# Kernel optimization log

Measured on AMD Instinct MI355X. Metric: run time of the kernel, lower is better.

Reference implementation:

```python
"""Two-layer hybrid decoder trunk with parallel head groups (Hymba-style).

Each layer: RMSNorm -> one combined input projection whose columns are split into
(a) a causal multi-scale pooling mixer (PoolFormer-style, 4 channel groups, trailing windows 2/4/8/16)
and (b) causal dilated sliding-window attention (LongNet-style, 3 head groups with (window, dilation)
= (128,1), (512,4), (2048,16), denominator-weighted combination), partial rotary on attention heads;
the head-group outputs are concatenated into one output projection and added to the residual.
Then RMSNorm -> squared-ReLU MLP -> residual add; then a Gemma-3n style per-layer input embedding
(p[i] projected to D_MODEL, times a sigmoid gate of the normalised residual) added to the residual.
Final RMSNorm.

Inputs: x (BATCH, SEQ, D_MODEL) f32, p (DEPTH, BATCH, SEQ, 256) f32, positions (BATCH, SEQ) int32,
plus per-layer stacked weights. Output: (BATCH, SEQ, D_MODEL).
"""
import jax, jax.numpy as jnp
from jax import lax

D_MODEL = 1024
BATCH = 4
SEQ = 8192
DEPTH = 2

HEAD_DIM = 64
POOL_WIDTH = D_MODEL // 4
POOL_WINDOWS = (2, 4, 8, 16)
N_POOL_GROUPS = len(POOL_WINDOWS)
POOL_GC = POOL_WIDTH // N_POOL_GROUPS
ATTN_WIDTH = D_MODEL - POOL_WIDTH
N_ATTN_HEADS = ATTN_WIDTH // HEAD_DIM
DIL_PATTERNS = ((128, 1), (512, 4), (2048, 16))
HEADS_PER_PATTERN = N_ATTN_HEADS // len(DIL_PATTERNS)
ROT_DIM = HEAD_DIM // 4
ROPE_THETA = 500000.0
BLK = 128
D_FF = 4 * D_MODEL
PLE_DIM = 256
EPS = 1e-6


def rmsnorm(x, g):
    xf = x.astype(jnp.float32)
    y = xf * lax.rsqrt(jnp.mean(xf * xf, axis=-1, keepdims=True) + EPS)
    return (y * g.astype(jnp.float32)).astype(x.dtype)


def rotary_tables(positions, dtype):
    inv_freq = ROPE_THETA ** (-jnp.arange(0, ROT_DIM, 2, dtype=jnp.float32) / ROT_DIM)
    ang = positions.astype(jnp.float32)[..., None] * inv_freq
    return jnp.cos(ang)[:, :, None, :].astype(dtype), jnp.sin(ang)[:, :, None, :].astype(dtype)


def apply_partial_rotary(x, cos, sin):
    half = ROT_DIM // 2
    x1 = x[..., :half]
    x2 = x[..., half:ROT_DIM]
    rot = jnp.concatenate([x1 * cos - x2 * sin, x2 * cos + x1 * sin], axis=-1)
    return jnp.concatenate([rot, x[..., ROT_DIM:]], axis=-1)


def pool_mixer(u, w, scale):
    B, S, _ = u.shape
    ug = u.reshape(B, S, N_POOL_GROUPS, POOL_GC).astype(jnp.float32)
    c = lax.cumsum(ug, axis=1)
    c0 = jnp.pad(c, ((0, 0), (1, 0), (0, 0), (0, 0)))
    t = jnp.arange(S, dtype=jnp.int32)
    win = jnp.array(POOL_WINDOWS, dtype=jnp.int32)
    lo = jnp.maximum(t[:, None] + 1 - win[None, :], 0)
    c_lo = jnp.take_along_axis(c0, lo[None, :, :, None], axis=1)
    cnt = (t[:, None] + 1 - lo).astype(jnp.float32)
    y = ((c - c_lo) / cnt[None, :, :, None] - ug).astype(u.dtype)
    y = jnp.einsum('bsgc,gcd->bsgd', y, w).reshape(B, S, POOL_WIDTH)
    return y * scale


def dilated_window_attention(q, k, v, window, dil):
    B, S, H, Dh = q.shape
    steps = window // dil
    L = -(-S // (dil * BLK)) * BLK
    pad = L * dil - S
    nb = L // BLK

    def to_strided(a):
        a = jnp.pad(a, ((0, 0), (0, pad), (0, 0), (0, 0)))
        a = a.reshape(B, L, dil, H, Dh).transpose(0, 2, 1, 3, 4)
        return a.reshape(B, dil, nb, BLK, H, Dh)

    def with_prev(a):
        prev = jnp.pad(a[:, :, :-1], ((0, 0), (0, 0), (1, 0), (0, 0), (0, 0), (0, 0)))
        return jnp.concatenate([prev, a], axis=3)

    qs = to_strided(q)
    kb = with_prev(to_strided(k))
    vb = with_prev(to_strided(v))
    s = jnp.einsum('brnqhd,brnkhd->brnhqk', qs, kb,
                   preferred_element_type=jnp.float32) * (HEAD_DIM ** -0.5)
    qi = jnp.arange(nb)[:, None] * BLK + jnp.arange(BLK)[None, :]
    ki = jnp.arange(nb)[:, None] * BLK - BLK + jnp.arange(2 * BLK)[None, :]
    dist = qi[:, :, None] - ki[:, None, :]
    valid = (dist >= 0) & (dist <= steps) & (ki[:, None, :] >= 0)
    s = jnp.where(valid[None, None, :, None], s, -jnp.inf)
    m = jnp.max(s, axis=-1, keepdims=True)
    e = jnp.exp(s - m)
    l = jnp.sum(e, axis=-1, keepdims=True)
    o = jnp.einsum('brnhqk,brnkhd->brnqhd', e / l, vb.astype(jnp.float32))
    lse = (m + jnp.log(l))[..., 0]
    o = o.reshape(B, dil, L, H, Dh).transpose(0, 2, 1, 3, 4).reshape(B, L * dil, H, Dh)[:, :S]
    lse = lse.transpose(0, 1, 2, 4, 3).reshape(B, dil, L, H).transpose(0, 2, 1, 3)
    lse = lse.reshape(B, L * dil, H)[:, :S]
    return o, lse


def dilated_mixer(q, k, v):
    outs, lses = [], []
    for g, (window, dil) in enumerate(DIL_PATTERNS):
        sl = slice(g * HEADS_PER_PATTERN, (g + 1) * HEADS_PER_PATTERN)
        o, lse = dilated_window_attention(q[:, :, sl], k[:, :, sl], v[:, :, sl], window, dil)
        outs.append(o)
        lses.append(lse)
    wts = jax.nn.softmax(jnp.stack(lses, axis=0), axis=0)
    o = jnp.concatenate([outs[g] * wts[g][..., None] for g in range(len(DIL_PATTERNS))], axis=2)
    B, S = q.shape[0], q.shape[1]
    return o.reshape(B, S, ATTN_WIDTH).astype(q.dtype)


def setup_inputs(seed: int = 0) -> dict:
    key = jax.random.key(seed)
    ks = jax.random.split(key, 16)
    f32 = jnp.float32
    n_in = POOL_WIDTH + 3 * ATTN_WIDTH
    return {
        "x": jax.random.normal(ks[0], (BATCH, SEQ, D_MODEL), f32),
        "p": jax.random.normal(ks[1], (DEPTH, BATCH, SEQ, PLE_DIM), f32),
        "positions": jnp.broadcast_to(jnp.arange(SEQ, dtype=jnp.int32), (BATCH, SEQ)),
        "norm1": 1.0 + 0.02 * jax.random.normal(ks[2], (DEPTH, D_MODEL), f32),
        "w_in": jax.random.normal(ks[3], (DEPTH, D_MODEL, n_in), f32) * D_MODEL ** -0.5,
        "pool_w": jax.random.normal(ks[4], (DEPTH, N_POOL_GROUPS, POOL_GC, POOL_GC), f32) * POOL_GC ** -0.5,
        "pool_scale": 1.0 + 0.02 * jax.random.normal(ks[5], (DEPTH, POOL_WIDTH), f32),
        "w_out": jax.random.normal(ks[6], (DEPTH, POOL_WIDTH + ATTN_WIDTH, D_MODEL), f32) * (POOL_WIDTH + ATTN_WIDTH) ** -0.5,
        "norm2": 1.0 + 0.02 * jax.random.normal(ks[7], (DEPTH, D_MODEL), f32),
        "w_up": jax.random.normal(ks[8], (DEPTH, D_MODEL, D_FF), f32) * D_MODEL ** -0.5,
        "w_down": jax.random.normal(ks[9], (DEPTH, D_FF, D_MODEL), f32) * D_FF ** -0.5,
        "norm3": 1.0 + 0.02 * jax.random.normal(ks[10], (DEPTH, D_MODEL), f32),
        "w_gate": jax.random.normal(ks[11], (DEPTH, D_MODEL, D_MODEL), f32) * D_MODEL ** -0.5,
        "w_ple": jax.random.normal(ks[12], (DEPTH, PLE_DIM, D_MODEL), f32) * PLE_DIM ** -0.5,
        "final_norm": 1.0 + 0.02 * jax.random.normal(ks[13], (D_MODEL,), f32),
    }


def reference(x, p, positions, norm1, w_in, pool_w, pool_scale, w_out, norm2, w_up, w_down,
              norm3, w_gate, w_ple, final_norm):
    B, S, _ = x.shape
    cos, sin = rotary_tables(positions, x.dtype)
    h = x
    for i in range(DEPTH):
        hn = rmsnorm(h, norm1[i])
        z = hn @ w_in[i]
        u = z[..., :POOL_WIDTH]
        q, k, v = jnp.split(z[..., POOL_WIDTH:], 3, axis=-1)
        q = apply_partial_rotary(q.reshape(B, S, N_ATTN_HEADS, HEAD_DIM), cos, sin)
        k = apply_partial_rotary(k.reshape(B, S, N_ATTN_HEADS, HEAD_DIM), cos, sin)
        v = v.reshape(B, S, N_ATTN_HEADS, HEAD_DIM)
        pool_out = pool_mixer(u, pool_w[i], pool_scale[i])
        attn_out = dilated_mixer(q, k, v)
        h = h + jnp.concatenate([pool_out, attn_out], axis=-1) @ w_out[i]
        hn = rmsnorm(h, norm2[i])
        h = h + jnp.square(jax.nn.relu(hn @ w_up[i])) @ w_down[i]
        gate = jax.nn.sigmoid(rmsnorm(h, norm3[i]) @ w_gate[i])
        h = h + gate * (p[i] @ w_ple[i])
    return rmsnorm(h, final_norm)
```

## Files before the change

kernel.hip:

```cpp
#include <hip/hip_runtime.h>
#include <hip/hip_cooperative_groups.h>
#include <cstdio>
#include <cstdint>
namespace cg = cooperative_groups;

#define LAS __attribute__((address_space(3)))
typedef unsigned short bf16_t;
typedef short bf16x8 __attribute__((ext_vector_type(8)));
typedef float f32x4 __attribute__((ext_vector_type(4)));
typedef float f32x16 __attribute__((ext_vector_type(16)));
typedef unsigned u32x4 __attribute__((ext_vector_type(4)));
typedef unsigned u32x2 __attribute__((ext_vector_type(2)));

constexpr int BATCH = 4, SEQ = 8192, DM = 1024, T = BATCH * SEQ, NIN = 2560, FF = 4096, PLE = 256, DEPTH = 2, NH = 12;
constexpr float EPS = 1e-6f;
constexpr int NWAVES = 8, NTHREADS = 512;
constexpr int LDS_BYTES = 135168;

constexpr size_t MiB = 1u << 20;
constexpr size_t WS_ROT = 0;
constexpr size_t WS_SSP = 2 * MiB;
constexpr size_t SSP_STRIDE = 2 * MiB;
constexpr size_t WS_POOLW = 16 * MiB;
constexpr size_t WS_BAR = 16 * MiB + 512 * 1024;
// ... 92 lines not shown
#define PG8_SCHED __builtin_amdgcn_sched_barrier(0)
#define PG8_VOFFB(dst, un) do { const int tid_ = wid * 64 + lane_now(); _Pragma("unroll") for (int _i = 0; _i < 2; ++_i) { int R_, C_; stage_rc(tid_ * 16 + _i * 8192, R_, C_); const int Rb_ = (R_ & ~31) + perm32(R_ & 31); dst[_i] = (unsigned)(S.bmap(un, Rb_) * K + C_) * 2u; } } while (0)
    Unit cur, nxt; int ui = 0;
    if (!S.next(0, cur)) return;
#pragma unroll
    for (int i = 0; i < 2; ++i) { int R, C; stage_rc(tid * 16 + i * 8192, R, C); voffA[i] = (unsigned)(R * K + C) * 2u; }
    PG8_VOFFB(voffB, cur);
    f32x4 acc[2][2][4][2];
#pragma unroll
    for (int a = 0; a < 2; ++a)
#pragma unroll
        for (int b = 0; b < 2; ++b)
#pragma unroll
            for (int m = 0; m < 4; ++m)
#pragma unroll
                for (int n = 0; n < 2; ++n) acc[a][b][m][n] = (f32x4){0.f, 0.f, 0.f, 0.f};
    bf16x8 At[4][2], B0[2][2], B1[2][2];
    const char* cA; const char* cB; S.ptrs(cur, cA, cB);
    PG8_STAGE(PG8_SB(0, 0), cB, voffB); PG8_STAGE(PG8_SB(0, 1), cB + hstepB, voffB); PG8_STAGE(PG8_SA(0, 0), cA, voffA); PG8_STAGE(PG8_SA(0, 1), cA + hstep, voffA);
    E.prep(cur, (LAS float*)(lds + STAGE_BYTES), tid);
    if (wr == 1) PG8_BAR;
    PG8_WAIT_V(2); PG8_BAR;
    PG8_STAGE(PG8_SB(1, 0), cB + kstep, voffB); PG8_STAGE(PG8_SA(1, 0), cA + kstep, voffA); PG8_STAGE(PG8_SB(1, 1), cB + hstepB + kstep, voffB);
    PG8_WAIT_V(6); PG8_BAR;
    for (;;) {
        const bool has_next = S.next(ui + 1, nxt);
        const char* nA = cA; const char* nB = cB;
        if (has_next) S.ptrs(nxt, nA, nB);
        unsigned vb[2]; vb[0] = voffB[0]; vb[1] = voffB[1];
        _Pragma("unroll 1") for (int t = 0; t < nt; t += 2) {
            const bool last = (t == nt - 2);
            const char* a1 = cA + (size_t)(t + 1) * kstep;
            const char* a2 = last ? nA : cA + (size_t)(t + 2) * kstep; const char* b2 = last ? nB : cB + (size_t)(t + 2) * kstep;
            const char* a3 = a2 + kstep; const char* b3 = b2 + kstep;
            if (last && has_next) PG8_VOFFB(vb, nxt);
            PG8_LDB(B0, 0, 0); PG8_LDB(B1, 0, 1); PG8_SCHED; PG8_LDA(At, 0, 0); PG8_STAGE(PG8_SA(1, 1), a1 + hstep, voffA);
            PG8_WAIT_V(8); PG8_WAIT_L(0); PG8_BAR; PG8_MMA(0, 0, At, B0); PG8_MMA(0, 1, At, B1); PG8_BAR; PG8_SCHED;
            PG8_LDA(At, 0, 1); PG8_STAGE(PG8_SB(0, 0), b2, vb); PG8_STAGE(PG8_SB(0, 1), b2 + hstepB, vb); PG8_STAGE(PG8_SA(0, 0), a2, voffA);
            PG8_WAIT_V(8); PG8_WAIT_L(0); PG8_BAR; PG8_MMA(1, 0, At, B0); PG8_MMA(1, 1, At, B1); PG8_BAR; PG8_SCHED;
            PG8_LDB(B0, 1, 0); PG8_LDB(B1, 1, 1); PG8_SCHED; PG8_LDA(At, 1, 0); PG8_STAGE(PG8_SA(0, 1), a2 + hstep, voffA);
            PG8_WAIT_V(8); PG8_WAIT_L(0); PG8_BAR; PG8_MMA(0, 0, At, B0); PG8_MMA(0, 1, At, B1); PG8_BAR; PG8_SCHED;
            PG8_LDA(At, 1, 1); PG8_STAGE(PG8_SB(1, 0), b3, vb); PG8_STAGE(PG8_SB(1, 1), b3 + hstepB, vb); PG8_STAGE(PG8_SA(1, 0), a3, voffA);
            PG8_WAIT_V(8); PG8_WAIT_L(0); PG8_BAR; PG8_MMA(1, 0, At, B0); PG8_MMA(1, 1, At, B1); PG8_BAR; PG8_SCHED;
        }
        if (wr == 0) PG8_BAR;
        f32x4 pf[4];
        if (Epi::HAS_RS && has_next && wid < 4) { const f32x4* p_ = (const f32x4*)(E.ssp + (size_t)(E.rs_row(nxt) + wid * 64 + lane_now()) * 16); pf[0] = p_[0]; pf[1] = p_[1]; pf[2] = p_[2]; pf[3] = p_[3]; }
        else { pf[0] = pf[1] = pf[2] = pf[3] = (f32x4){1.f, 1.f, 1.f, 1.f}; }
        PG8_SCHED;
        { const int ln_e = lane_now(); int fr_e = ln_e & 15, fq_e = ln_e >> 4; asm volatile("" : "+v"(fr_e), "+v"(fq_e));
          E(acc, cur, wr, wc, fr_e, fq_e, (const LAS float*)(lds + STAGE_BYTES + (ui & 1) * 1024)); }
        if (!has_next) break;
        if (Epi::HAS_RS && wid < 4) { const f32x4 a_ = pf[0], b_ = pf[1], c_ = pf[2], d_ = pf[3];
            const float s_ = ((a_[0] + a_[1]) + (a_[2] + a_[3])) + ((b_[0] + b_[1]) + (b_[2] + b_[3])) + ((c_[0] + c_[1]) + (c_[2] + c_[3])) + ((d_[0] + d_[1]) + (d_[2] + d_[3]));
            int t2_ = wid * 64 + lane_now(); asm volatile("" : "+v"(t2_));
            ((LAS float*)(lds + STAGE_BYTES + ((ui + 1) & 1) * 1024))[t2_] = __builtin_amdgcn_rsqf(s_ * (1.0f / DM) + EPS); }
#pragma unroll
        for (int a = 0; a < 2; ++a)
#pragma unroll
            for (int b = 0; b < 2; ++b)
#pragma unroll
                for (int m = 0; m < 4; ++m)
#pragma unroll
                    for (int n = 0; n < 2; ++n) acc[a][b][m][n] = (f32x4){0.f, 0.f, 0.f, 0.f};
        cur = nxt; cA = nA; cB = nB; voffB[0] = vb[0]; voffB[1] = vb[1]; ++ui;
        if (wr == 1) PG8_BAR;
    }
    PG8_WAIT_V(0);
    PG8_BAR;
#undef PG8_SA
#undef PG8_SB
#undef PG8_STAGE
#undef PG8_LDA
#undef PG8_LDB
#undef PG8_MMA
#undef PG8_WAIT_V
#undef PG8_WAIT_L
#undef PG8_BAR
#undef PG8_SCHED
#undef PG8_VOFFB
}

typedef f32x4 Acc[2][2][4][2];
__device__ __forceinline__ u32x4 xchg8(u32x4 v) { u32x4 r;
#pragma unroll
    for (int e = 0; e < 4; ++e) r[e] = (unsigned)__builtin_amdgcn_update_dpp(0, (int)v[e], 0x128, 0xf, 0xf, false);
    return r; }
#define FULL_LINE_STORE(ptr_, ld_, rowbase_, colbase_, o0_, o1_) do { u32x4 dA_, dB_; \
        _Pragma("unroll") for (int e_ = 0; e_ < 4; ++e_) { dA_[e_] = (unsigned)__builtin_amdgcn_update_dpp((int)(o0_)[e_], (int)(o1_)[e_], 0x128, 0xf, 0xc, false); \
                                                          dB_[e_] = (unsigned)__builtin_amdgcn_update_dpp((int)(o1_)[e_], (int)(o0_)[e_], 0x128, 0xf, 0x3, false); } \
        bf16_t* p_ = (ptr_) + (size_t)((rowbase_) + (fr & 7)) * (ld_) + (colbase_) + (fr >> 3) * 32; \
        *(u32x4*)p_ = dA_; *(u32x4*)(p_ + (size_t)8 * (ld_)) = dB_; } while (0)

struct EpiIn {
    const float* ssp; unsigned char* ws;
    static constexpr bool HAS_RS = true;
    __device__ __forceinline__ int rs_row(const Unit& u) const { return (u.kind == 0 ? u.pm : u.pn) * BM; }
    __device__ __forceinline__ void prep(const Unit& u, LAS float* rsl, int tid) const { if (tid < 256) rsl[tid] = row_rs(ssp, rs_row(u) + tid); }
    __device__ __forceinline__ void operator()(const Acc& acc, const Unit& u, int wr, int wc, int fr, int fq, const LAS float* rsl) const {
        const float* rot = (const float*)(ws + WS_ROT); bf16_t* U = (bf16_t*)(ws + WS_BIG + BIG_U); bf16_t* Q = (bf16_t*)(ws + WS_BIG + BIG_Q); bf16_t* Kb = (bf16_t*)(ws + WS_BIG + BIG_K); bf16_t* VT = (bf16_t*)(ws + WS_BIG + BIG_VT);
        if (u.kind == 0) {
            const int pn = u.pn;
#pragma unroll
            for (int ai = 0; ai < 2; ++ai)
#pragma unroll
                for (int m = 0; m < 4; ++m) {
                    const int row = u.pm * BM + ai * HALF + wr * 64 + m * 16 + fr;
                    const float rs = rsl[ai * HALF + wr * 64 + m * 16 + fr];
                    if (pn == 0) {
#pragma unroll
                        for (int bj = 0; bj < 2; ++bj) { const int gp = bj * 2 + (wc >> 1), ks = (wc & 1) * 2 + (fq >> 1), hfq = fq & 1;
                            *(u32x4*)(U + ((size_t)(((row >> 5) * 4 + gp) * 4 + ks) * 2 + hfq) * 256 + (row & 31) * 8) = pack8(acc[ai][bj][m][0] * rs, acc[ai][bj][m][1] * rs); }
                    } else {
                        const int reg = (pn - 1) / 3, hb = ((pn - 1) % 3) * 4, shq = 2 * ((pn - 1) % 3);
                        bf16_t* dst = reg ? Kb : Q;
                        const int b = row / SEQ, ts = row % SEQ;
                        const bool rotw = (wc & 1) == 0;
                        f32x4 c0 = {1.f, 1.f, 1.f, 1.f}, c1 = c0, s0 = {0.f, 0.f, 0.f, 0.f}, s1 = s0;
                        if (rotw) { const f32x4* rp = (const f32x4*)(rot + (size_t)row * 16); c0 = rp[0]; c1 = rp[1]; s0 = rp[2]; s1 = rp[3]; }
#pragma unroll
                        for (int bj = 0; bj < 2; ++bj) {
                            const int head = hb + bj * 2 + (wc >> 1), d0 = (wc & 1) * 32 + 8 * fq;
                            f32x4 v0 = acc[ai][bj][m][0] * rs, v1 = acc[ai][bj][m][1] * rs;
                            if (rotw) {
                                f32x4 p0, p1;
#pragma unroll
                                for (int e = 0; e < 4; ++e) { p0[e] = shx(v0[e], 16, fq * 16 + fr); p1[e] = shx(v1[e], 16, fq * 16 + fr); }
                                if (fq < 2) { const float sg = (fq == 0) ? -1.f : 1.f; v0 = v0 * c0 + (p0 * s0) * sg; v1 = v1 * c1 + (p1 * s1) * sg; }
                            }
                            const int idxq = ts >> shq, sl = idxq & 31, slot = reg ? ((sl & 19) | ((sl & 4) << 1) | ((sl & 8) >> 1)) : sl;
                            *(u32x4*)(dst + ((size_t)(b * NH + head) * SEQ + (size_t)(ts & ((1 << shq) - 1)) * (SEQ >> shq) + (idxq & ~31)) * 64 + (d0 >> 3) * 256 + slot * 8) = pack8(v0, v1);
                        }
                    }
                }
        } else {
            const int g = u.pm, sh = 2 * g, per = 128 >> sh;
            const int tok0 = u.pn * BM, b = tok0 / SEQ, ts0 = tok0 % SEQ;
            const int n0 = wc * 32 + 8 * fq, rres = n0 >> (7 - sh), i0 = n0 & (per - 1);
#pragma unroll
            for (int ai = 0; ai < 2; ++ai)
#pragma unroll
                for (int m = 0; m < 4; ++m) {
                    const int vr = ai * HALF + wr * 64 + m * 16 + fr, hh = 4 * g + (vr >> 6), d = vr & 63;
                    bf16_t* base = VT + (size_t)(b * NH + hh) * 64 * SEQ + (size_t)rres * (SEQ >> sh) * 64 + (d >> 5) * 512 + (d & 31) * 8;
#pragma unroll
                    for (int bj = 0; bj < 2; ++bj) {
                        const int idx0 = ((ts0 + bj * HALF) >> sh) + i0;
                        f32x4 v0 = acc[ai][bj][m][0], v1 = acc[ai][bj][m][1];
                        const LAS float* rp = rsl + bj * HALF + (i0 << sh) + rres;
#pragma unroll
                        for (int e = 0; e < 4; ++e) { v0[e] *= rp[e << sh]; v1[e] *= rp[(e + 4) << sh]; }
                        *(u32x4*)(base + (size_t)(idx0 >> 5) * 2048 + ((idx0 >> 4) & 1) * 1024 + ((idx0 >> 3) & 1) * 256) = pack8(v0, v1);
                    }
                }
        }
    }
};

struct EpiRes {
    const bf16_t* resid; bf16_t* hb; float* ssp_out;
    static constexpr bool HAS_RS = false; const float* ssp = nullptr;
    __device__ __forceinline__ int rs_row(const Unit&) const { return 0; }
    __device__ __forceinline__ void prep(const Unit&, LAS float*, int) const {}
    __device__ __forceinline__ void operator()(const Acc& acc, const Unit& u, int wr, int wc, int fr, int fq, const LAS float* rsl) const {
        const int col0 = u.pn * BM + wc * 64 + 8 * fq;
        const size_t off0 = (size_t)(u.pm * BM + wr * 64 + fr) * DM + col0;
        u32x4 rw[2][4][2];
#pragma unroll
        for (int ai = 0; ai < 2; ++ai)
#pragma unroll
            for (int m = 0; m < 4; ++m)
#pragma unroll
                for (int bj = 0; bj < 2; ++bj) rw[ai][m][bj] = *(const u32x4*)(resid + off0 + (size_t)(ai * HALF + m * 16) * DM + bj * 32);
        asm volatile("" ::: "memory"); __builtin_amdgcn_sched_barrier(0);
#pragma unroll
        for (int ai = 0; ai < 2; ++ai)
#pragma unroll
            for (int m = 0; m < 4; ++m) {
                const int row = u.pm * BM + ai * HALF + wr * 64 + m * 16 + fr; float sq = 0.f; u32x4 o[2];
#pragma unroll
                for (int bj = 0; bj < 2; ++bj) {
                    const u32x4 w = rw[ai][m][bj];
                    const f32x4 r0 = {bf_lo(w.x), bf_hi(w.x), bf_lo(w.y), bf_hi(w.y)}, r1 = {bf_lo(w.z), bf_hi(w.z), bf_lo(w.w), bf_hi(w.w)};
                    const f32x4 v0 = acc[ai][bj][m][0] + r0, v1 = acc[ai][bj][m][1] + r1;
                    sq += (v0[0] * v0[0] + v0[1] * v0[1]) + (v0[2] * v0[2] + v0[3] * v0[3]) + (v1[0] * v1[0] + v1[1] * v1[1]) + (v1[2] * v1[2] + v1[3] * v1[3]);
                    o[bj] = pack8(v0, v1);
                }
                FULL_LINE_STORE(hb, DM, u.pm * BM + ai * HALF + wr * 64 + m * 16, col0, o[0], o[1]);
                sq += shx(sq, 16, fq * 16 + fr); sq += shx(sq, 32, fq * 16 + fr);
                if (fq == 0) ssp_out[(size_t)row * 16 + u.pn * 4 + wc] = sq;
            }
    }
};

struct EpiUp {
    const float* ssp; bf16_t* O;
    static constexpr bool HAS_RS = true;
    __device__ __forceinline__ int rs_row(const Unit& u) const { return u.pm * BM; }
    __device__ __forceinline__ void prep(const Unit& u, LAS float* rsl, int tid) const { if (tid < 256) rsl[tid] = row_rs(ssp, u.pm * BM + tid); }
    __device__ __forceinline__ void operator()(const Acc& acc, const Unit& u, int wr, int wc, int fr, int fq, const LAS float* rsl) const {
        const int col0 = u.pn * BM + wc * 64 + 8 * fq;
#pragma unroll
        for (int ai = 0; ai < 2; ++ai)
#pragma unroll
            for (int m = 0; m < 4; ++m) {
                const float rs = rsl[ai * HALF + wr * 64 + m * 16 + fr]; u32x4 o[2];
#pragma unroll
                for (int bj = 0; bj < 2; ++bj) {
                    f32x4 v0 = acc[ai][bj][m][0] * rs, v1 = acc[ai][bj][m][1] * rs;
#pragma unroll
                    for (int e = 0; e < 4; ++e) { v0[e] = fmaxf(v0[e], 0.f); v1[e] = fmaxf(v1[e], 0.f); }
                    v0 = v0 * v0; v1 = v1 * v1;
                    o[bj] = pack8(v0, v1);
                }
                FULL_LINE_STORE(O, FF, u.pm * BM + ai * HALF + wr * 64 + m * 16, col0, o[0], o[1]);
            }
    }
};

struct EpiPle {
    bf16_t* O;
    static constexpr bool HAS_RS = false; const float* ssp = nullptr;
    __device__ __forceinline__ int rs_row(const Unit&) const { return 0; }
    __device__ __forceinline__ void prep(const Unit&, LAS float*, int) const {}
    __device__ __forceinline__ void operator()(const Acc& acc, const Unit& u, int wr, int wc, int fr, int fq, const LAS float* rsl) const {
        const int col0 = u.pn * BM + wc * 64 + 8 * fq;
#pragma unroll
        for (int ai = 0; ai < 2; ++ai)
#pragma unroll
            for (int m = 0; m < 4; ++m) {
                const u32x4 o0 = pack8(acc[ai][0][m][0], acc[ai][0][m][1]), o1 = pack8(acc[ai][1][m][0], acc[ai][1][m][1]);
                FULL_LINE_STORE(O, DM, u.pm * BM + ai * HALF + wr * 64 + m * 16, col0, o0, o1);
            }
    }
};

struct EpiGate {
    const float* ssp; const bf16_t* HBr; bf16_t* EH; float* ssp_out;
    static constexpr bool HAS_RS = true;
    __device__ __forceinline__ int rs_row(const Unit& u) const { return u.pm * BM; }
    __device__ __forceinline__ void prep(const Unit& u, LAS float* rsl, int tid) const { if (tid < 256) rsl[tid] = row_rs(ssp, u.pm * BM + tid); }
    __device__ __forceinline__ void operator()(const Acc& acc, const Unit& u, int wr, int wc, int fr, int fq, const LAS float* rsl) const {
        const int col0 = u.pn * BM + wc * 64 + 8 * fq;
        const size_t off0 = (size_t)(u.pm * BM + wr * 64 + fr) * DM + col0;
#pragma unroll
        for (int ai = 0; ai < 2; ++ai) {
            u32x4 hwv[4][2], ewv[4][2];
#pragma unroll
            for (int m = 0; m < 4; ++m)
#pragma unroll
                for (int bj = 0; bj < 2; ++bj) { const size_t off = off0 + (size_t)(ai * HALF + m * 16) * DM + bj * 32; hwv[m][bj] = *(const u32x4*)(HBr + off); ewv[m][bj] = *(const u32x4*)(EH + off); }
            asm volatile("" ::: "memory"); __builtin_amdgcn_sched_barrier(0);
#pragma unroll
            for (int m = 0; m < 4; ++m) {
                const int row = u.pm * BM + ai * HALF + wr * 64 + m * 16 + fr; const float rs = rsl[ai * HALF + wr * 64 + m * 16 + fr]; float sq = 0.f; u32x4 o[2];
#pragma unroll
                for (int bj = 0; bj < 2; ++bj) {
                    const u32x4 ew = ewv[m][bj], hw = hwv[m][bj];
                    const f32x4 e0 = {bf_lo(ew.x), bf_hi(ew.x), bf_lo(ew.y), bf_hi(ew.y)}, e1 = {bf_lo(ew.z), bf_hi(ew.z), bf_lo(ew.w), bf_hi(ew.w)};
                    f32x4 v0 = {bf_lo(hw.x), bf_hi(hw.x), bf_lo(hw.y), bf_hi(hw.y)}, v1 = {bf_lo(hw.z), bf_hi(hw.z), bf_lo(hw.w), bf_hi(hw.w)};
#pragma unroll
                    for (int e = 0; e < 4; ++e) {
                        const float g0 = __builtin_amdgcn_rcpf(1.0f + __builtin_amdgcn_exp2f(-1.4426950408889634f * rs * acc[ai][bj][m][0][e])), g1 = __builtin_amdgcn_rcpf(1.0f + __builtin_amdgcn_exp2f(-1.4426950408889634f * rs * acc[ai][bj][m][1][e]));
                        v0[e] += g0 * e0[e]; v1[e] += g1 * e1[e];
                    }
                    sq += (v0[0] * v0[0] + v0[1] * v0[1]) + (v0[2] * v0[2] + v0[3] * v0[3]) + (v1[0] * v1[0] + v1[1] * v1[1]) + (v1[2] * v1[2] + v1[3] * v1[3]);
                    o[bj] = pack8(v0, v1);
                }
                FULL_LINE_STORE(EH, DM, u.pm * BM + ai * HALF + wr * 64 + m * 16, col0, o[0], o[1]);
                sq += shx(sq, 16, fq * 16 + fr); sq += shx(sq, 32, fq * 16 + fr);
                if (fq == 0) ssp_out[(size_t)row * 16 + u.pn * 4 + wc] = sq;
            }
        }
    }
};
}

struct Args { const float* in[15]; float* out; unsigned char* ws; unsigned long long seq0, seq1; int nseq, pad; };
typedef const __attribute__((address_space(4))) Args* ArgsP;

struct Frame {
    LAS unsigned char* lds; unsigned char* ws;
    int tid, lane, wave, G, bx;
};

__device__ __forceinline__ void p0_transpose_item(const float* W, const float* gain, int K, int N, bf16_t* WT, LAS float* scr, int item, int lane) {
    const int nblk = N / 32, kb = item / nblk, nb = item % nblk, k0 = 64 * kb, n0 = 32 * nb;
    const int kr = lane >> 3, nc = (lane & 7) * 4;
    f32x4 v[8]; float gk[8];
#pragma unroll
    for (int i = 0; i < 8; ++i) { v[i] = *(const f32x4*)(W + (size_t)(k0 + 8 * i + kr) * N + n0 + nc); gk[i] = gain ? gain[k0 + 8 * i + kr] : 1.0f; }
#pragma unroll
    for (int i = 0; i < 8; ++i) { LAS float* d = scr + (8 * i + kr) * 33 + nc; d[0] = v[i][0] * gk[i]; d[1] = v[i][1] * gk[i]; d[2] = v[i][2] * gk[i]; d[3] = v[i][3] * gk[i]; }
    asm volatile("s_waitcnt lgkmcnt(0)" ::: "memory");
    const int c = lane & 7;
#pragma unroll
    for (int j = 0; j < 4; ++j) { const int n = (lane >> 3) + 8 * j; const LAS float* s = scr + (8 * c) * 33 + n;
        u32x4 o; o.x = cvt_pk_bf16(s[0 * 33], s[1 * 33]); o.y = cvt_pk_bf16(s[2 * 33], s[3 * 33]); o.z = cvt_pk_bf16(s[4 * 33], s[5 * 33]); o.w = cvt_pk_bf16(s[6 * 33], s[7 * 33]);
        *(u32x4*)(WT + (size_t)(n0 + n) * K + k0 + 8 * c) = o; }
    asm volatile("s_waitcnt lgkmcnt(0)" ::: "memory");
}

__device__ __forceinline__ void sincos_acc(float ang, float& s, float& c) {
    const float kf = rintf(ang * 0.63661977236758134f);
    float r = fmaf(-kf, 1.5707855224609375f, ang);
    r = fmaf(-kf, 1.0804334124e-05f, r);
    const float r2 = r * r;
    float sp = 2.7557319e-6f; sp = fmaf(sp, r2, -1.9841270e-4f); sp = fmaf(sp, r2, 8.3333333e-3f); sp = fmaf(sp, r2, -1.6666667e-1f);
    const float sn = fmaf(r * r2, sp, r);
    float cp = -2.7557319e-7f; cp = fmaf(cp, r2, 2.4801587e-5f); cp = fmaf(cp, r2, -1.3888889e-3f); cp = fmaf(cp, r2, 4.1666667e-2f); cp = fmaf(cp, r2, -0.5f);
    const float cs = fmaf(cp, r2, 1.0f);
    const int q = ((int)kf) & 3;
    s = (q == 0) ? sn : (q == 1) ? cs : (q == 2) ? -sn : -cs;
    c = (q == 0) ? cs : (q == 1) ? -sn : (q == 2) ? -cs : sn;
}

__device__ __forceinline__ void p0_prologue(const Frame& F, ArgsP ap) {
    LAS float* scr = (LAS float*)(F.lds + F.wave * 16384);
    const int gw = F.bx * NWAVES + F.wave, NGW = F.G * NWAVES;
    constexpr int I_IN = 16 * 80, I_OUT = 16 * 32, I_UP = 16 * 128, I_DOWN = 64 * 32, I_GATE = 16 * 32, I_PLE = 4 * 32;
    constexpr int I_LAYER = I_IN + I_OUT + I_UP + I_DOWN + I_GATE + I_PLE;
    for (int it = gw; it < DEPTH * I_LAYER; it += NGW) {
        const int l = it / I_LAYER; int r = it % I_LAYER;
        unsigned char* wl = F.ws + WS_W + (size_t)l * W_LAYER;
        if (r < I_IN) { p0_transpose_item(ap->in[4] + (size_t)l * DM * NIN, ap->in[3] + l * DM, DM, NIN, (bf16_t*)(wl + W_IN), scr, r, F.lane); continue; } r -= I_IN;
        if (r < I_OUT) { p0_transpose_item(ap->in[7] + (size_t)l * DM * DM, nullptr, DM, DM, (bf16_t*)(wl + W_OUT), scr, r, F.lane); continue; } r -= I_OUT;
        if (r < I_UP) { p0_transpose_item(ap->in[9] + (size_t)l * DM * FF, ap->in[8] + l * DM, DM, FF, (bf16_t*)(wl + W_UP), scr, r, F.lane); continue; } r -= I_UP;
        if (r < I_DOWN) { p0_transpose_item(ap->in[10] + (size_t)l * FF * DM, nullptr, FF, DM, (bf16_t*)(wl + W_DOWN), scr, r, F.lane); continue; } r -= I_DOWN;
        if (r < I_GATE) { p0_transpose_item(ap->in[12] + (size_t)l * DM * DM, ap->in[11] + l * DM, DM, DM, (bf16_t*)(wl + W_GATE), scr, r, F.lane); continue; } r -= I_GATE;
        p0_transpose_item(ap->in[13] + (size_t)l * PLE * DM, nullptr, PLE, DM, (bf16_t*)(wl + W_PLE), scr, r, F.lane);
    }
    {
        bf16_t* hb = (bf16_t*)(F.ws + WS_E); float* ssp = (float*)(F.ws + WS_SSP); const float* xin = ap->in[0];
        for (int m0 = gw; m0 < T; m0 += 4 * NGW) {
            f32x4 v[4][4];
#pragma unroll
            for (int q = 0; q < 4; ++q) { const int m = (m0 + q * NGW < T) ? m0 + q * NGW : m0; const f32x4* xr = (const f32x4*)(xin + (size_t)m * DM) + F.lane;
#pragma unroll
                for (int j = 0; j < 4; ++j) v[q][j] = xr[64 * j]; }
#pragma unroll
            for (int q = 0; q < 4; ++q) { const int m = m0 + q * NGW; if (m < T) {
                u32x2* o8 = (u32x2*)(hb + (size_t)m * DM) + F.lane; float s = 0.f;
#pragma unroll
                for (int j = 0; j < 4; ++j) { const f32x4 w4 = v[q][j]; s += (w4[0] * w4[0] + w4[1] * w4[1]) + (w4[2] * w4[2] + w4[3] * w4[3]);
                    u32x2 w; w.x = cvt_pk_bf16(w4[0], w4[1]); w.y = cvt_pk_bf16(w4[2], w4[3]); o8[64 * j] = w; }
                s = wave_sum(s, F.lane);
                if (F.lane < 16) ssp[(size_t)m * 16 + F.lane] = (F.lane == 0) ? s : 0.f; } }
        }
    }
    {
        const int gt = F.bx * NTHREADS + F.tid, NGT = F.G * NTHREADS; constexpr int N4 = DEPTH * T * PLE / 4;
        const f32x4* src = (const f32x4*)ap->in[1]; u32x2* dst = (u32x2*)(F.ws + WS_PB);
// ... 18 lines not shown
        }
        bf16_t* pw = (bf16_t*)(F.ws + WS_POOLW); const float* pwi = ap->in[5];
        for (int e = gt; e < DEPTH * 4 * 64 * 64; e += NGT) {
            const int c = e & 63, d = (e >> 6) & 63, lg = e >> 12;
            const float v = pwi[((size_t)lg * 64 + c) * 64 + d];
            pw[e] = (bf16_t)(cvt_pk_bf16(v, 0.f) & 0xffffu);
        }
    }
}

template <int GP>
__device__ __forceinline__ void pool_task(const bf16_t* U, const bf16_t* PW, const float* pscale, bf16_t* MIX, int b, int ts0, int l31, int hf) {
    constexpr int WIN = 2 << GP, KSB = (GP == 3) ? 2 : 4;
    asm volatile("" : "+v"(l31), "+v"(hf));
    const int ts = ts0 + l31, row = b * SEQ + ts;
    const int cnt = (ts + 1 < WIN) ? (ts + 1) : WIN;
    const float rc = 1.0f / (float)cnt;
    f32x16 o[2];
#pragma unroll
    for (int e = 0; e < 16; ++e) { o[0][e] = 0.f; o[1][e] = 0.f; }
#pragma unroll
    for (int kb = 0; kb < 4; kb += KSB) {
        u32x4 wv[KSB][WIN]; bf16x8 wf[KSB][2];
#pragma unroll
        for (int k2 = 0; k2 < KSB; ++k2) {
            const int ks = kb + k2;
            const bf16_t* ub = U + ((size_t)GP * 4 + ks) * 512 + hf * 256;
#pragma unroll
            for (int i = 0; i < WIN; ++i) { const int rw = row - ((i < cnt) ? i : 0); wv[k2][i] = *(const u32x4*)(ub + (size_t)(rw >> 5) * 8192 + (rw & 31) * 8); }
#pragma unroll
            for (int dt = 0; dt < 2; ++dt) wf[k2][dt] = *(const bf16x8*)(PW + ((size_t)GP * 64 + 32 * dt + l31) * 64 + 16 * ks + 8 * hf);
        }
        asm volatile("" ::: "memory"); __builtin_amdgcn_sched_barrier(0);
#pragma unroll
        for (int k2 = 0; k2 < KSB; ++k2) {
            float sum[8], own[8];
            { const u32x4 w = wv[k2][0];
              own[0] = bf_lo(w.x); own[1] = bf_hi(w.x); own[2] = bf_lo(w.y); own[3] = bf_hi(w.y); own[4] = bf_lo(w.z); own[5] = bf_hi(w.z); own[6] = bf_lo(w.w); own[7] = bf_hi(w.w); }
#pragma unroll
            for (int e = 0; e < 8; ++e) sum[e] = own[e];
#pragma unroll
            for (int i = 1; i < WIN; ++i) {
                const float wgt = (i < cnt) ? 1.0f : 0.0f; const u32x4 w = wv[k2][i];
                sum[0] += wgt * bf_lo(w.x); sum[1] += wgt * bf_hi(w.x); sum[2] += wgt * bf_lo(w.y); sum[3] += wgt * bf_hi(w.y);
                sum[4] += wgt * bf_lo(w.z); sum[5] += wgt * bf_hi(w.z); sum[6] += wgt * bf_lo(w.w); sum[7] += wgt * bf_hi(w.w);
            }
            u32x4 yw;
            yw.x = cvt_pk_bf16(sum[0] * rc - own[0], sum[1] * rc - own[1]); yw.y = cvt_pk_bf16(sum[2] * rc - own[2], sum[3] * rc - own[3]);
            yw.z = cvt_pk_bf16(sum[4] * rc - own[4], sum[5] * rc - own[5]); yw.w = cvt_pk_bf16(sum[6] * rc - own[6], sum[7] * rc - own[7]);
            const bf16x8 yf = __builtin_bit_cast(bf16x8, yw);
#pragma unroll
            for (int dt = 0; dt < 2; ++dt) o[dt] = __builtin_amdgcn_mfma_f32_32x32x16_bf16(wf[k2][dt], yf, o[dt], 0, 0, 0);
        }
    }
    bf16_t* orow = MIX + (size_t)row * DM + GP * 64;
#pragma unroll
    for (int dt = 0; dt < 2; ++dt)
#pragma unroll
        for (int p = 0; p < 2; ++p) {
            const int d = 32 * dt + 16 * p + 4 * hf;
            const f32x4 sa = *(const f32x4*)(pscale + GP * 64 + d), sb = *(const f32x4*)(pscale + GP * 64 + d + 8);
            const unsigned ax = cvt_pk_bf16(o[dt][8 * p + 0] * sa[0], o[dt][8 * p + 1] * sa[1]), ay = cvt_pk_bf16(o[dt][8 * p + 2] * sa[2], o[dt][8 * p + 3] * sa[3]);
            const unsigned bx = cvt_pk_bf16(o[dt][8 * p + 4] * sb[0], o[dt][8 * p + 5] * sb[1]), by = cvt_pk_bf16(o[dt][8 * p + 6] * sb[2], o[dt][8 * p + 7] * sb[3]);
            const auto r0 = __builtin_amdgcn_permlane32_swap(ax, bx, false, false); const auto r1 = __builtin_amdgcn_permlane32_swap(ay, by, false, false);
            const u32x4 w = {r0[0], r1[0], r0[1], r1[1]};
            *(u32x4*)(orow + 32 * dt + 16 * p + 8 * hf) = w;
        }
}

__device__ __forceinline__ void attn_pool_phase(const Frame& F, ArgsP ap, int layer) {
    LAS float* lse = (LAS float*)F.lds;
    const bf16_t* U = (const bf16_t*)(F.ws + WS_BIG + BIG_U);
    const bf16_t* Q = (const bf16_t*)(F.ws + WS_BIG + BIG_Q);
    const bf16_t* Kb = (const bf16_t*)(F.ws + WS_BIG + BIG_K);
    const bf16_t* VT = (const bf16_t*)(F.ws + WS_BIG + BIG_VT);
    bf16_t* MIX = (bf16_t*)(F.ws + WS_BIG + BIG_MIX);
    const bf16_t* PW = (const bf16_t*)(F.ws + WS_POOLW) + (size_t)layer * 4 * 64 * 64;
    const float* pscale = ap->in[6] + layer * 256;
    const int lane = F.lane, l31 = lane & 31, hf = lane >> 5;
    const float NEG = -INFINITY;
    for (int unit = F.bx; unit < 256; unit += F.G) {
        const int pair = (unit & 7) * 2 + (unit >> 7), b = pair >> 2, j = pair & 3, span = (unit >> 3) & 15;
        const int ts_base = span * 512;
        bf16x8 qf[4], kf[5][4];
#define LOAD_QK(ti_) do { int ln_ = F.lane; asm volatile("" : "+v"(ln_)); const int g_ = (ti_) >> 4, x_ = (ti_) & 15, sh_ = 2 * g_, tpr_ = 16 >> sh_, r_ = x_ / tpr_, i0_ = (ts_base >> sh_) + 32 * (x_ % tpr_); \
            const size_t hrow_ = (size_t)(b * NH + 4 * g_ + j) * SEQ + (size_t)r_ * (SEQ >> sh_); const bf16_t* Qs_ = Q + hrow_ * 64; const bf16_t* Ks_ = Kb + hrow_ * 64; \
            _Pragma("unroll") for (int ks = 0; ks < 4; ++ks) qf[ks] = *(const bf16x8*)(Qs_ + (size_t)i0_ * 64 + ks * 512 + ln_ * 8); \
            _Pragma("unroll") for (int kt = 0; kt < 5; ++kt) { const int kb_ = i0_ - 128 + 32 * kt, kbc_ = kb_ < 0 ? 0 : kb_; \
                _Pragma("unroll") for (int ks = 0; ks < 4; ++ks) kf[kt][ks] = *(const bf16x8*)(Ks_ + (size_t)kbc_ * 64 + ks * 512 + ln_ * 8); } } while (0)
        LOAD_QK(F.wave);
        for (int ti = F.wave; ti < 48; ti += NWAVES) {
            int lane = F.lane; asm volatile("" : "+v"(lane));
            const int l31 = lane & 31, hf = lane >> 5;
            const int g = ti >> 4, x = ti & 15, sh = 2 * g;
            const int tpr = 16 >> sh, r = x / tpr, i0 = (ts_base >> sh) + 32 * (x % tpr);
            const int hh = 4 * g + j;
            const size_t hrow = (size_t)(b * NH + hh) * SEQ + (size_t)r * (SEQ >> sh);
            const bf16_t* Qs = Q + hrow * 64;
            const bf16_t* Ks = Kb + hrow * 64;
            const bf16_t* VTs = VT + hrow * 64;
            const int qi = i0 + l31, tq = (qi << sh) + r;
            f32x16 s[5];
            asm volatile("" ::: "memory"); __builtin_amdgcn_sched_barrier(0);
#pragma unroll
            for (int kt = 0; kt < 5; ++kt) {
#pragma unroll
                for (int e = 0; e < 16; ++e) s[kt][e] = 0.f;
#pragma unroll
                for (int ks = 0; ks < 4; ++ks) s[kt] = __builtin_amdgcn_mfma_f32_32x32x16_bf16(kf[kt][ks], qf[ks], s[kt], 0, 0, 0);
            }
            bf16x8 vf[5][2][2];
#define LOAD_VF(kt_) do { const int kb_ = i0 - 128 + 32 * (kt_), kbc_ = kb_ < 0 ? 0 : kb_; const bf16_t* vblk_ = VTs + (size_t)(kbc_ >> 5) * 2048 + lane * 8; \
                _Pragma("unroll") for (int s2 = 0; s2 < 2; ++s2) _Pragma("unroll") for (int dt = 0; dt < 2; ++dt) vf[kt_][s2][dt] = *(const bf16x8*)(vblk_ + (s2 * 2 + dt) * 512); } while (0)
            LOAD_VF(0); LOAD_VF(1); LOAD_VF(2); LOAD_VF(3); LOAD_VF(4);
            asm volatile("" ::: "memory"); __builtin_amdgcn_sched_barrier(0);
            float mx = NEG;
#pragma unroll
            for (int kt = 0; kt < 5; ++kt) {
                const bool tv = (i0 - 128 + 32 * kt) >= 0;
#pragma unroll
                for (int e = 0; e < 16; ++e) {
                    const int kk = 16 * (e >> 3) + 8 * hf + (e & 7);
                    const bool valid = tv && (kt == 0 ? (kk >= l31) : kt == 4 ? (kk <= l31) : true);
                    s[kt][e] = valid ? s[kt][e] : NEG;
                    mx = fmaxf(mx, s[kt][e]);
                }
            }
            mx = fmaxf(mx, shx(mx, 32, lane));
            const float cs = 0.125f * 1.4426950408889634f;
            const float mc = mx * cs;
            float lsum = 0.f;
            f32x16 o[2];
#pragma unroll
            for (int e = 0; e < 16; ++e) { o[0][e] = 0.f; o[1][e] = 0.f; }
#pragma unroll
            for (int kt = 0; kt < 5; ++kt) {
#pragma unroll
                for (int e = 0; e < 16; ++e) { const float p = __builtin_amdgcn_exp2f(s[kt][e] * cs - mc); s[kt][e] = p; lsum += p; }
#pragma unroll
                for (int s2 = 0; s2 < 2; ++s2) {
                    u32x4 pw;
                    pw.x = cvt_pk_bf16(s[kt][8 * s2 + 0], s[kt][8 * s2 + 1]); pw.y = cvt_pk_bf16(s[kt][8 * s2 + 2], s[kt][8 * s2 + 3]);
                    pw.z = cvt_pk_bf16(s[kt][8 * s2 + 4], s[kt][8 * s2 + 5]); pw.w = cvt_pk_bf16(s[kt][8 * s2 + 6], s[kt][8 * s2 + 7]);
                    const bf16x8 pf = __builtin_bit_cast(bf16x8, pw);
#pragma unroll
                    for (int dt = 0; dt < 2; ++dt) o[dt] = __builtin_amdgcn_mfma_f32_32x32x16_bf16(vf[kt][s2][dt], pf, o[dt], 0, 0, 0);
                }
            }
#undef LOAD_VF
            { const int tn_ = (ti + NWAVES < 48) ? ti + NWAVES : ti; LOAD_QK(tn_); }
            asm volatile("" ::: "memory"); __builtin_amdgcn_sched_barrier(0);
            lsum += shx(lsum, 32, lane);
            const float inv = 1.0f / lsum;
            bf16_t* orow = MIX + (size_t)(b * SEQ + tq) * DM + 256 + hh * 64;
#pragma unroll
            for (int dt = 0; dt < 2; ++dt)
#pragma unroll
                for (int p = 0; p < 2; ++p) {
                    const unsigned ax = cvt_pk_bf16(o[dt][8 * p + 0] * inv, o[dt][8 * p + 1] * inv), ay = cvt_pk_bf16(o[dt][8 * p + 2] * inv, o[dt][8 * p + 3] * inv);
                    const unsigned bx = cvt_pk_bf16(o[dt][8 * p + 4] * inv, o[dt][8 * p + 5] * inv), by = cvt_pk_bf16(o[dt][8 * p + 6] * inv, o[dt][8 * p + 7] * inv);
                    const auto r0 = __builtin_amdgcn_permlane32_swap(ax, bx, false, false); const auto r1 = __builtin_amdgcn_permlane32_swap(ay, by, false, false);
                    const u32x4 w = {r0[0], r1[0], r0[1], r1[1]};
                    *(u32x4*)(orow + 32 * dt + 16 * p + 8 * hf) = w;
                }
            if (hf == 0) lse[g * 512 + (tq - ts_base)] = mx * 0.125f + __logf(lsum);
        }
#undef LOAD_QK
        {
            const int ts0 = ts_base + 128 * j + 32 * (F.wave >> 1);
            if (F.wave & 1) { pool_task<0>(U, PW, pscale, MIX, b, ts0, l31, hf); pool_task<1>(U, PW, pscale, MIX, b, ts0, l31, hf); pool_task<2>(U, PW, pscale, MIX, b, ts0, l31, hf); }
            else            { pool_task<3>(U, PW, pscale, MIX, b, ts0, l31, hf); }
        }
        __syncthreads();
        for (int it0 = F.tid; it0 < 512 * 24; it0 += 12 * NTHREADS) {
            u32x4 wv[12]; u32x4* pp[12]; float wt[12];
#pragma unroll
            for (int q = 0; q < 12; ++q) {
                const int it = it0 + q * NTHREADS, tl = it / 24, rem = it % 24, g = rem >> 3, ch = rem & 7;
                pp[q] = (u32x4*)(MIX + (size_t)(b * SEQ + ts_base + tl) * DM + 256 + (4 * g + j) * 64 + ch * 8);
                wv[q] = *pp[q];
                const float l0 = lse[tl], l1 = lse[512 + tl], l2 = lse[1024 + tl];
                const float mxl = fmaxf(l0, fmaxf(l1, l2));
                const float e0 = __expf(l0 - mxl), e1 = __expf(l1 - mxl), e2 = __expf(l2 - mxl);
                wt[q] = ((g == 0) ? e0 : (g == 1) ? e1 : e2) / (e0 + e1 + e2);
            }
#pragma unroll
            for (int q = 0; q < 12; ++q) {
                const u32x4 w = wv[q]; const float t = wt[q]; u32x4 o;
                o.x = cvt_pk_bf16(bf_lo(w.x) * t, bf_hi(w.x) * t); o.y = cvt_pk_bf16(bf_lo(w.y) * t, bf_hi(w.y) * t);
                o.z = cvt_pk_bf16(bf_lo(w.z) * t, bf_hi(w.z) * t); o.w = cvt_pk_bf16(bf_lo(w.w) * t, bf_hi(w.w) * t);
                *pp[q] = o;
            }
        }
        __syncthreads();
    }
}

__device__ __forceinline__ void final_norm_phase(const Frame& F, ArgsP ap) {
    const float* fin = ap->in[14]; float* outp = ap->out;
    const bf16_t* hsrc = (const bf16_t*)(F.ws + WS_E);
    const int gw = F.bx * NWAVES + F.wave, NGW = F.G * NWAVES;
    f32x4 gv[4];
#pragma unroll
    for (int j = 0; j < 2; ++j) { gv[2 * j] = *(const f32x4*)(fin + 512 * j + 8 * F.lane); gv[2 * j + 1] = *(const f32x4*)(fin + 512 * j + 8 * F.lane + 4); }
    for (int m0 = gw; m0 < T; m0 += 4 * NGW) {
        u32x4 w[4][2];
#pragma unroll
        for (int q = 0; q < 4; ++q) { const int m = (m0 + q * NGW < T) ? m0 + q * NGW : m0;
#pragma unroll
            for (int j = 0; j < 2; ++j) w[q][j] = *(const u32x4*)(hsrc + (size_t)m * DM + 512 * j + 8 * F.lane); }
        asm volatile("" ::: "memory"); __builtin_amdgcn_sched_barrier(0);
#pragma unroll
        for (int q = 0; q < 4; ++q) { const int m = m0 + q * NGW; if (m < T) {
            f32x4 v[4]; float s = 0.f;
#pragma unroll
            for (int j = 0; j < 2; ++j) { const u32x4 x = w[q][j];
                v[2 * j] = (f32x4){bf_lo(x.x), bf_hi(x.x), bf_lo(x.y), bf_hi(x.y)}; v[2 * j + 1] = (f32x4){bf_lo(x.z), bf_hi(x.z), bf_lo(x.w), bf_hi(x.w)}; }
#pragma unroll
            for (int j = 0; j < 4; ++j) s += (v[j][0] * v[j][0] + v[j][1] * v[j][1]) + (v[j][2] * v[j][2] + v[j][3] * v[j][3]);
            const float rs = 1.0f / sqrtf(wave_sum(s, F.lane) * (1.0f / DM) + EPS);
#pragma unroll
            for (int j = 0; j < 2; ++j) { float* o = outp + (size_t)m * DM + 512 * j + 8 * F.lane; *(f32x4*)o = v[2 * j] * rs * gv[2 * j]; *(f32x4*)(o + 4) = v[2 * j + 1] * rs * gv[2 * j + 1]; }
        } }
    }
}

#define XB_TMO      128
#define XB_XCNT(j)  (256  + 64 * (j))
#define XB_XSUB(j)  (1280 + 64 * (j))
#define XB_XGEN(j)  (2304 + 64 * (j))
#define XB_TOP      3328
#define XB_TOPGEN   3392
#define XCD_BAR_WORDS 3456
#define XB_SPIN_CAP (1u << 22)
__device__ __forceinline__ unsigned xb_ld(unsigned* p)              { return __hip_atomic_load(p, __ATOMIC_RELAXED, __HIP_MEMORY_SCOPE_AGENT); }
__device__ __forceinline__ unsigned xb_add(unsigned* p, unsigned v) { return __hip_atomic_fetch_add(p, v, __ATOMIC_RELAXED, __HIP_MEMORY_SCOPE_AGENT); }
__device__ __forceinline__ unsigned xb_xcc_id() { return (unsigned)__builtin_amdgcn_s_getreg((3 << 11) | 20) & 0xFu; }
#define XB_SPIN(cond, bar) do { unsigned _sp = 0; while (cond) { __builtin_amdgcn_s_sleep(1); \
    if ((++_sp & 255u) == 0u) { if (xb_ld(&(bar)[XB_TMO])) break; if (_sp > XB_SPIN_CAP) { atomicAdd(&(bar)[XB_TMO], 1u); break; } } } } while (0)
__device__ __forceinline__ void xcd_barrier_complete(unsigned* bar, unsigned x, unsigned& nloc, unsigned& nx) {
    const unsigned G = gridDim.x;
    unsigned sum, cnt, mine, sp = 0u;
    for (;;) {
        sum = 0u; cnt = 0u; mine = 0u;
#pragma unroll
        for (unsigned j = 0; j < 16; ++j) { const unsigned c = xb_ld(&bar[XB_XCNT(j)]); sum += c; cnt += (c > 0u) ? 1u : 0u; mine = (j == x) ? c : mine; }
        if (sum == G) break;
        __builtin_amdgcn_s_sleep(1);
        if ((++sp & 255u) == 0u) { if (xb_ld(&bar[XB_TMO])) break; if (sp > XB_SPIN_CAP) { atomicAdd(&bar[XB_TMO], 1u); break; } }
    }
// ... 132 lines not shown
```

Before: 1.992 ms.

## Use buffer stores with streaming cache policy in GEMM epilogues; drop Q/K prefetch

GEMM epilogue stores (residual, MLP up, PLE, gated residual outputs) now go through raw buffer stores built from a buffer resource descriptor. The descriptor sets a cache-policy bit and uses 32-bit byte offsets, which aims to cut address arithmetic and cache pollution from large streaming writes. Separately, the attention loop no longer prefetches the next tile's Q/K fragments during the current tile and loads them at the start of each iteration instead. That lowers register pressure but exposes the load latency. The 32-bit offsets also assume each buffer stays under 4 GiB.

```diff
diff --git a/kernel.hip b/kernel.hip
--- a/kernel.hip
+++ b/kernel.hip
@@ -198,6 +198,8 @@
 }
 
 typedef f32x4 Acc[2][2][4][2];
+__device__ __forceinline__ __amdgpu_buffer_rsrc_t wt_rsrc(void* base, unsigned bytes) { return __builtin_amdgcn_make_buffer_rsrc(base, (short)0, (int)bytes, 0x00020000); }
+__device__ __forceinline__ void wt_store16(__amdgpu_buffer_rsrc_t r, unsigned byte_off, u32x4 v) { __builtin_amdgcn_raw_buffer_store_b128(v, r, byte_off, 0, 16); }
 __device__ __forceinline__ u32x4 xchg8(u32x4 v) { u32x4 r;
 #pragma unroll
     for (int e = 0; e < 4; ++e) r[e] = (unsigned)__builtin_amdgcn_update_dpp(0, (int)v[e], 0x128, 0xf, 0xf, false);
@@ -205,8 +207,8 @@
 #define FULL_LINE_STORE(ptr_, ld_, rowbase_, colbase_, o0_, o1_) do { u32x4 dA_, dB_; \
         _Pragma("unroll") for (int e_ = 0; e_ < 4; ++e_) { dA_[e_] = (unsigned)__builtin_amdgcn_update_dpp((int)(o0_)[e_], (int)(o1_)[e_], 0x128, 0xf, 0xc, false); \
                                                           dB_[e_] = (unsigned)__builtin_amdgcn_update_dpp((int)(o1_)[e_], (int)(o0_)[e_], 0x128, 0xf, 0x3, false); } \
-        bf16_t* p_ = (ptr_) + (size_t)((rowbase_) + (fr & 7)) * (ld_) + (colbase_) + (fr >> 3) * 32; \
-        *(u32x4*)p_ = dA_; *(u32x4*)(p_ + (size_t)8 * (ld_)) = dB_; } while (0)
+        const unsigned b_ = (unsigned)(((rowbase_) + (fr & 7)) * (ld_) + (colbase_) + (fr >> 3) * 32) * 2u; \
+        wt_store16(ptr_, b_, dA_); wt_store16(ptr_, b_ + 16u * (ld_), dB_); } while (0)
 
 struct EpiIn {
     const float* ssp; unsigned char* ws;
@@ -281,6 +283,7 @@
     __device__ __forceinline__ void operator()(const Acc& acc, const Unit& u, int wr, int wc, int fr, int fq, const LAS float* rsl) const {
         const int col0 = u.pn * BM + wc * 64 + 8 * fq;
         const size_t off0 = (size_t)(u.pm * BM + wr * 64 + fr) * DM + col0;
+        const __amdgpu_buffer_rsrc_t orsrc = wt_rsrc((void*)hb, (unsigned)T * DM * 2u);
         u32x4 rw[2][4][2];
 #pragma unroll
         for (int ai = 0; ai < 2; ++ai)
@@ -302,7 +305,7 @@
                     sq += (v0[0] * v0[0] + v0[1] * v0[1]) + (v0[2] * v0[2] + v0[3] * v0[3]) + (v1[0] * v1[0] + v1[1] * v1[1]) + (v1[2] * v1[2] + v1[3] * v1[3]);
                     o[bj] = pack8(v0, v1);
                 }
-                FULL_LINE_STORE(hb, DM, u.pm * BM + ai * HALF + wr * 64 + m * 16, col0, o[0], o[1]);
+                FULL_LINE_STORE(orsrc, DM, u.pm * BM + ai * HALF + wr * 64 + m * 16, col0, o[0], o[1]);
                 sq += shx(sq, 16, fq * 16 + fr); sq += shx(sq, 32, fq * 16 + fr);
                 if (fq == 0) ssp_out[(size_t)row * 16 + u.pn * 4 + wc] = sq;
             }
@@ -316,6 +319,7 @@
     __device__ __forceinline__ void prep(const Unit& u, LAS float* rsl, int tid) const { if (tid < 256) rsl[tid] = row_rs(ssp, u.pm * BM + tid); }
     __device__ __forceinline__ void operator()(const Acc& acc, const Unit& u, int wr, int wc, int fr, int fq, const LAS float* rsl) const {
         const int col0 = u.pn * BM + wc * 64 + 8 * fq;
+        const __amdgpu_buffer_rsrc_t orsrc = wt_rsrc((void*)O, (unsigned)T * FF * 2u);
 #pragma unroll
         for (int ai = 0; ai < 2; ++ai)
 #pragma unroll
@@ -329,7 +333,7 @@
                     v0 = v0 * v0; v1 = v1 * v1;
                     o[bj] = pack8(v0, v1);
                 }
-                FULL_LINE_STORE(O, FF, u.pm * BM + ai * HALF + wr * 64 + m * 16, col0, o[0], o[1]);
+                FULL_LINE_STORE(orsrc, FF, u.pm * BM + ai * HALF + wr * 64 + m * 16, col0, o[0], o[1]);
             }
     }
 };
@@ -341,12 +345,13 @@
     __device__ __forceinline__ void prep(const Unit&, LAS float*, int) const {}
     __device__ __forceinline__ void operator()(const Acc& acc, const Unit& u, int wr, int wc, int fr, int fq, const LAS float* rsl) const {
         const int col0 = u.pn * BM + wc * 64 + 8 * fq;
+        const __amdgpu_buffer_rsrc_t orsrc = wt_rsrc((void*)O, (unsigned)T * DM * 2u);
 #pragma unroll
         for (int ai = 0; ai < 2; ++ai)
 #pragma unroll
             for (int m = 0; m < 4; ++m) {
                 const u32x4 o0 = pack8(acc[ai][0][m][0], acc[ai][0][m][1]), o1 = pack8(acc[ai][1][m][0], acc[ai][1][m][1]);
-                FULL_LINE_STORE(O, DM, u.pm * BM + ai * HALF + wr * 64 + m * 16, col0, o0, o1);
+                FULL_LINE_STORE(orsrc, DM, u.pm * BM + ai * HALF + wr * 64 + m * 16, col0, o0, o1);
             }
     }
 };
@@ -358,6 +363,7 @@
     __device__ __forceinline__ void prep(const Unit& u, LAS float* rsl, int tid) const { if (tid < 256) rsl[tid] = row_rs(ssp, u.pm * BM + tid); }
     __device__ __forceinline__ void operator()(const Acc& acc, const Unit& u, int wr, int wc, int fr, int fq, const LAS float* rsl) const {
         const int col0 = u.pn * BM + wc * 64 + 8 * fq;
+        const __amdgpu_buffer_rsrc_t orsrc = wt_rsrc((void*)EH, (unsigned)T * DM * 2u);
         const size_t off0 = (size_t)(u.pm * BM + wr * 64 + fr) * DM + col0;
 #pragma unroll
         for (int ai = 0; ai < 2; ++ai) {
@@ -383,7 +389,7 @@
                     sq += (v0[0] * v0[0] + v0[1] * v0[1]) + (v0[2] * v0[2] + v0[3] * v0[3]) + (v1[0] * v1[0] + v1[1] * v1[1]) + (v1[2] * v1[2] + v1[3] * v1[3]);
                     o[bj] = pack8(v0, v1);
                 }
-                FULL_LINE_STORE(EH, DM, u.pm * BM + ai * HALF + wr * 64 + m * 16, col0, o[0], o[1]);
+                FULL_LINE_STORE(orsrc, DM, u.pm * BM + ai * HALF + wr * 64 + m * 16, col0, o[0], o[1]);
                 sq += shx(sq, 16, fq * 16 + fr); sq += shx(sq, 32, fq * 16 + fr);
                 if (fq == 0) ssp_out[(size_t)row * 16 + u.pn * 4 + wc] = sq;
             }
@@ -568,13 +574,6 @@
     for (int unit = F.bx; unit < 256; unit += F.G) {
         const int pair = (unit & 7) * 2 + (unit >> 7), b = pair >> 2, j = pair & 3, span = (unit >> 3) & 15;
         const int ts_base = span * 512;
-        bf16x8 qf[4], kf[5][4];
-#define LOAD_QK(ti_) do { int ln_ = F.lane; asm volatile("" : "+v"(ln_)); const int g_ = (ti_) >> 4, x_ = (ti_) & 15, sh_ = 2 * g_, tpr_ = 16 >> sh_, r_ = x_ / tpr_, i0_ = (ts_base >> sh_) + 32 * (x_ % tpr_); \
-            const size_t hrow_ = (size_t)(b * NH + 4 * g_ + j) * SEQ + (size_t)r_ * (SEQ >> sh_); const bf16_t* Qs_ = Q + hrow_ * 64; const bf16_t* Ks_ = Kb + hrow_ * 64; \
-            _Pragma("unroll") for (int ks = 0; ks < 4; ++ks) qf[ks] = *(const bf16x8*)(Qs_ + (size_t)i0_ * 64 + ks * 512 + ln_ * 8); \
-            _Pragma("unroll") for (int kt = 0; kt < 5; ++kt) { const int kb_ = i0_ - 128 + 32 * kt, kbc_ = kb_ < 0 ? 0 : kb_; \
-                _Pragma("unroll") for (int ks = 0; ks < 4; ++ks) kf[kt][ks] = *(const bf16x8*)(Ks_ + (size_t)kbc_ * 64 + ks * 512 + ln_ * 8); } } while (0)
-        LOAD_QK(F.wave);
         for (int ti = F.wave; ti < 48; ti += NWAVES) {
             int lane = F.lane; asm volatile("" : "+v"(lane));
             const int l31 = lane & 31, hf = lane >> 5;
@@ -586,7 +585,17 @@
             const bf16_t* Ks = Kb + hrow * 64;
             const bf16_t* VTs = VT + hrow * 64;
             const int qi = i0 + l31, tq = (qi << sh) + r;
+            bf16x8 qf[4];
+#pragma unroll
+            for (int ks = 0; ks < 4; ++ks) qf[ks] = *(const bf16x8*)(Qs + (size_t)i0 * 64 + ks * 512 + lane * 8);
             f32x16 s[5];
+            bf16x8 kf[5][4];
+#pragma unroll
+            for (int kt = 0; kt < 5; ++kt) {
+                const int kb = i0 - 128 + 32 * kt, kbc = kb < 0 ? 0 : kb;
+#pragma unroll
+                for (int ks = 0; ks < 4; ++ks) kf[kt][ks] = *(const bf16x8*)(Ks + (size_t)kbc * 64 + ks * 512 + lane * 8);
+            }
             asm volatile("" ::: "memory"); __builtin_amdgcn_sched_barrier(0);
 #pragma unroll
             for (int kt = 0; kt < 5; ++kt) {
@@ -634,8 +643,6 @@
                 }
             }
 #undef LOAD_VF
-            { const int tn_ = (ti + NWAVES < 48) ? ti + NWAVES : ti; LOAD_QK(tn_); }
-            asm volatile("" ::: "memory"); __builtin_amdgcn_sched_barrier(0);
             lsum += shx(lsum, 32, lane);
             const float inv = 1.0f / lsum;
             bf16_t* orow = MIX + (size_t)(b * SEQ + tq) * DM + 256 + hh * 64;
@@ -651,7 +658,6 @@
                 }
             if (hf == 0) lse[g * 512 + (tq - ts_base)] = mx * 0.125f + __logf(lsum);
         }
-#undef LOAD_QK
         {
             const int ts0 = ts_base + 128 * j + 32 * (F.wave >> 1);
             if (F.wave & 1) { pool_task<0>(U, PW, pscale, MIX, b, ts0, l31, hf); pool_task<1>(U, PW, pscale, MIX, b, ts0, l31, hf); pool_task<2>(U, PW, pscale, MIX, b, ts0, l31, hf); }
```

Result: no change. 1.955 ms (-1.9%).
